# Optimization experiments

Measured on AMD Instinct MI355X. Metric: run time of the kernel, lower is better.

## Reference

```python
"""Hybrid decoder block: Hymba-style meta tokens, a Griffin-style gated parallel merge of RWKV-7 time mixing and FoX forgetting attention, then a SwiGLU FFN.

Inputs: x (BATCH, SEQ, D_MODEL) float32 plus learned parameters (per-layer tensors carry a leading DEPTH axis).
Output: (BATCH, SEQ, D_MODEL); the 16 prepended meta-token positions are dropped.
"""
import jax, jax.numpy as jnp
from jax import lax

D_MODEL = 2048
BATCH = 4
SEQ = 4096
DEPTH = 1

N_META = 16
HEAD_DIM = 64
RWKV_HEADS = 16
RWKV_WIDTH = RWKV_HEADS * HEAD_DIM
FOX_HEADS = 16
FOX_WIDTH = FOX_HEADS * HEAD_DIM
DECAY_LORA = 96
AAA_LORA = 96
GATE_LORA = 256
D_FF = -(-8 * D_MODEL // (3 * 256)) * 256
Q_BLOCK = 128
RMS_EPS = 1e-6
GN_EPS = 64e-5
ATTN_SCALE = HEAD_DIM ** -0.5

RWKV_SPLITS = (RWKV_WIDTH, 2 * RWKV_WIDTH, 3 * RWKV_WIDTH,
               3 * RWKV_WIDTH + DECAY_LORA, 3 * RWKV_WIDTH + DECAY_LORA + AAA_LORA)
RWKV_COLS = 3 * RWKV_WIDTH + DECAY_LORA + AAA_LORA + GATE_LORA
FOX_SPLITS = (FOX_WIDTH, 2 * FOX_WIDTH, 3 * FOX_WIDTH)
FOX_COLS = 3 * FOX_WIDTH + FOX_HEADS
N_IN = RWKV_COLS + FOX_COLS + 2 * D_MODEL


F32 = jnp.float32


def _rms(x, g):
    xf = x.astype(F32)
    xf = xf * lax.rsqrt(jnp.mean(xf * xf, axis=-1, keepdims=True) + RMS_EPS)
    return xf.astype(x.dtype) * g


def _wkv7_scan(r, w, k, v, a, b):
    B, L, H, N = r.shape

    def step(S, inp):
        r_t, w_t, k_t, v_t, a_t, b_t = inp
        sa = jnp.einsum('bhvk,bhk->bhv', S, a_t)
        S = (S * w_t[:, :, None, :] + sa[..., None] * b_t[:, :, None, :]
             + v_t[..., None] * k_t[:, :, None, :])
        return S, jnp.einsum('bhvk,bhk->bhv', S, r_t)

    xs = tuple(jnp.swapaxes(t, 0, 1) for t in (r, w, k, v, a, b))
    _, y = lax.scan(step, jnp.zeros((B, H, N, N), F32), xs)
    return jnp.swapaxes(y, 0, 1)


def _rwkv7(z, w0, w2, a0, a2, g2, k_k, k_a, r_k, gn_w, gn_b):
    B, L, _ = z.shape
    r, k, v, wd, ad, gd = jnp.split(z, RWKV_SPLITS, axis=-1)
    w_log = -jax.nn.softplus(-(w0 + jnp.tanh(wd) @ w2).astype(F32)) - 0.5
    decay = jnp.exp(-jnp.exp(w_log))
    a = jax.nn.sigmoid((a0 + ad @ a2).astype(F32))
    g = jax.nn.sigmoid(gd) @ g2
    heads = lambda t: t.reshape(B, L, RWKV_HEADS, HEAD_DIM)
    kk = heads((k * k_k).astype(F32))
    kk = kk / jnp.maximum(jnp.sqrt(jnp.sum(kk * kk, axis=-1, keepdims=True)), 1e-12)
    kf = k.astype(F32) * (1.0 + (a - 1.0) * k_a.astype(F32))
    rh, kh, vh, ah, dh = heads(r.astype(F32)), heads(kf), heads(v.astype(F32)), heads(a), heads(decay)
    y = _wkv7_scan(rh, dh, kh, vh, -kk, kk * ah)
    mu = jnp.mean(y, axis=-1, keepdims=True)
    var = jnp.mean(jnp.square(y - mu), axis=-1, keepdims=True)
    y = (y - mu) * lax.rsqrt(var + GN_EPS)
    y = y * gn_w.astype(F32).reshape(RWKV_HEADS, HEAD_DIM) + gn_b.astype(F32).reshape(RWKV_HEADS, HEAD_DIM)
    y = y + jnp.sum(rh * kh * r_k.astype(F32), axis=-1, keepdims=True) * vh
    return y.reshape(B, L, RWKV_WIDTH).astype(z.dtype) * g


def _fox(z, q_g, k_g, f_bias):
    B, L, _ = z.shape
    q, k, v, fl = jnp.split(z, FOX_SPLITS, axis=-1)
    q = _rms(q.reshape(B, L, FOX_HEADS, HEAD_DIM), q_g)
    k = _rms(k.reshape(B, L, FOX_HEADS, HEAD_DIM), k_g)
    v = v.reshape(B, L, FOX_HEADS, HEAD_DIM)
    log_f = jax.nn.log_sigmoid(fl.astype(F32) + f_bias.astype(F32))
    c = jnp.swapaxes(jnp.cumsum(log_f, axis=1), 1, 2)
    bounds = [(0, N_META)] + [(s, min(s + Q_BLOCK, L)) for s in range(N_META, L, Q_BLOCK)]
    outs = []
    for s, e in bounds:
        sc = jnp.einsum('bqhd,bkhd->bhqk', q[:, s:e], k[:, :e]).astype(F32) * ATTN_SCALE
        sc = sc + c[:, :, s:e, None] - c[:, :, None, :e]
        causal = jnp.arange(s, e)[:, None] >= jnp.arange(e)[None, :]
        p = jax.nn.softmax(jnp.where(causal, sc, -jnp.inf), axis=-1)
        outs.append(jnp.einsum('bhqk,bkhd->bqhd', p.astype(v.dtype), v[:, :e]))
    return jnp.concatenate(outs, axis=1).reshape(B, L, FOX_WIDTH)


def _layer(h, n1, w_in, mu, w0, w2, a0, a2, g2, k_k, k_a, r_k, gn_w, gn_b,
           q_g, k_g, f_bias, w_a, w_b, w_o, n2, w_gu, w_dn):
    xn = _rms(h, n1)
    proj = xn @ w_in
    z_rwkv, z_fox, z_gate = jnp.split(proj, (RWKV_COLS, RWKV_COLS + FOX_COLS), axis=-1)
    z_prev = jnp.pad(z_rwkv, ((0, 0), (1, 0), (0, 0)))[:, :-1]
    z_rwkv = z_rwkv + (z_prev - z_rwkv) * mu
    y_a = _rwkv7(z_rwkv, w0, w2, a0, a2, g2, k_k, k_a, r_k, gn_w, gn_b)
    y_b = _fox(z_fox, q_g, k_g, f_bias)
    gates = jax.nn.sigmoid(z_gate.astype(F32)).astype(h.dtype)
    g_a, g_b = jnp.split(gates, 2, axis=-1)
    merged = g_a * (y_a @ w_a) + g_b * (y_b @ w_b)
    h = h + merged @ w_o
    gate, up = jnp.split(_rms(h, n2) @ w_gu, 2, axis=-1)
    return h + (jax.nn.silu(gate) * up) @ w_dn


def setup_inputs(seed: int = 0) -> dict:
    key = jax.random.key(seed)
    ks = jax.random.split(key, 24)
    nrm = lambda k, shape, scale: jax.random.normal(k, shape, F32) * scale
    Dp = DEPTH
    return {
        'x': nrm(ks[0], (BATCH, SEQ, D_MODEL), 1.0),
        'meta_tokens': nrm(ks[1], (N_META, D_MODEL), 1.0),
        'norm1_g': 1.0 + nrm(ks[2], (Dp, D_MODEL), 0.05),
        'w_in': nrm(ks[3], (Dp, D_MODEL, N_IN), D_MODEL ** -0.5),
        'rwkv_mu': jax.random.uniform(ks[4], (Dp, RWKV_COLS), F32, 0.0, 1.0),
        'rwkv_w0': jax.random.uniform(ks[5], (Dp, RWKV_WIDTH), F32, -5.0, -1.0),
        'rwkv_w2': nrm(ks[6], (Dp, DECAY_LORA, RWKV_WIDTH), 0.5 * DECAY_LORA ** -0.5),
        'rwkv_a0': nrm(ks[7], (Dp, RWKV_WIDTH), 0.1),
        'rwkv_a2': nrm(ks[8], (Dp, AAA_LORA, RWKV_WIDTH), 0.5 * AAA_LORA ** -0.5),
        'rwkv_g2': nrm(ks[9], (Dp, GATE_LORA, RWKV_WIDTH), GATE_LORA ** -0.5),
        'rwkv_k_k': 0.85 + nrm(ks[10], (Dp, RWKV_WIDTH), 0.05),
        'rwkv_k_a': 1.0 + nrm(ks[11], (Dp, RWKV_WIDTH), 0.05),
        'rwkv_r_k': nrm(ks[12], (Dp, RWKV_HEADS, HEAD_DIM), 0.1),
        'rwkv_gn_w': 1.0 + nrm(ks[13], (Dp, RWKV_WIDTH), 0.05),
        'rwkv_gn_b': nrm(ks[14], (Dp, RWKV_WIDTH), 0.01),
        'fox_q_norm_g': 1.0 + nrm(ks[15], (Dp, HEAD_DIM), 0.05),
        'fox_k_norm_g': 1.0 + nrm(ks[16], (Dp, HEAD_DIM), 0.05),
        'fox_f_bias': jax.random.uniform(ks[17], (Dp, FOX_HEADS), F32, 1.0, 4.0),
        'w_branch_a': nrm(ks[18], (Dp, RWKV_WIDTH, D_MODEL), RWKV_WIDTH ** -0.5),
        'w_branch_b': nrm(ks[19], (Dp, FOX_WIDTH, D_MODEL), FOX_WIDTH ** -0.5),
        'w_o': nrm(ks[20], (Dp, D_MODEL, D_MODEL), D_MODEL ** -0.5),
        'norm2_g': 1.0 + nrm(ks[21], (Dp, D_MODEL), 0.05),
        'w_gate_up': nrm(ks[22], (Dp, D_MODEL, 2 * D_FF), D_MODEL ** -0.5),
        'w_down': nrm(ks[23], (Dp, D_FF, D_MODEL), D_FF ** -0.5),
    }


def reference(x, meta_tokens, norm1_g, w_in, rwkv_mu, rwkv_w0, rwkv_w2, rwkv_a0, rwkv_a2,
              rwkv_g2, rwkv_k_k, rwkv_k_a, rwkv_r_k, rwkv_gn_w, rwkv_gn_b, fox_q_norm_g,
              fox_k_norm_g, fox_f_bias, w_branch_a, w_branch_b, w_o, norm2_g, w_gate_up, w_down):
    B = x.shape[0]
    meta = jnp.broadcast_to(meta_tokens.astype(x.dtype)[None], (B, N_META, D_MODEL))
    h = jnp.concatenate([meta, x], axis=1)
    for l in range(DEPTH):
        h = _layer(h, norm1_g[l], w_in[l], rwkv_mu[l], rwkv_w0[l], rwkv_w2[l], rwkv_a0[l],
                   rwkv_a2[l], rwkv_g2[l], rwkv_k_k[l], rwkv_k_a[l], rwkv_r_k[l], rwkv_gn_w[l],
                   rwkv_gn_b[l], fox_q_norm_g[l], fox_k_norm_g[l], fox_f_bias[l], w_branch_a[l],
                   w_branch_b[l], w_o[l], norm2_g[l], w_gate_up[l], w_down[l])
    return h[:, N_META:]
```

## Files before the change

### kernel.hip

```cpp
#include <hip/hip_runtime.h>
#include <hip/hip_cooperative_groups.h>
#include <cstdio>
#include <cstdint>
namespace cg = cooperative_groups;
namespace pg8 {
#define PG8_LAS __attribute__((address_space(3)))
typedef unsigned short bf16_t;
typedef short bf16x8 __attribute__((ext_vector_type(8)));
typedef float f32x4 __attribute__((ext_vector_type(4)));
typedef unsigned u32x4 __attribute__((ext_vector_type(4)));
constexpr int BM = 256, BK = 64, HALF = 128, HTB = HALF * BK * 2  , STAGE_BYTES = 8 * HTB, NXCD = 8, WGM = 8;

__host__ __device__ __forceinline__ int lds_byte(int r, int c) { const int st = (r >> 4) * 2 + (c >> 5), rr = r & 15, cc = c & 31, ob = rr * 64 + cc * 2; return st * 1024 + (ob ^ (((ob >> 9) & 1) << 5)); }
__host__ __device__ __forceinline__ void stage_rc(int b, int& R, int& C) { const int st = b / 1024, sb = b % 1024, swz = sb ^ (((sb >> 9) & 1) << 5); R = (st >> 1) * 16 + swz / 64; C = (st & 1) * 32 + (swz % 64) / 2; }
__host__ __device__ __forceinline__ int perm32(int rho) { const int n = rho >> 4, i = rho & 15; return 8 * (i >> 2) + 4 * n + (i & 3); }

struct Unit { int pm, pn; };
struct Gemm { const bf16_t* A; const bf16_t* Bt; int M, N, K; };

struct StaticOrder {
    int nM, nN, nwg, G, c;
    __host__ __device__ void init(int M, int N, int G_, int c_) { nM = M / BM; nN = N / BM; nwg = nM * nN; G = G_; c = c_; }
    __host__ __device__ bool next(int i, Unit& u) const {
        const long L = (long)i * G + c; if (L >= nwg) return false;
// ... 126 lines not shown
#undef PG8_BAR
#undef PG8_SCHED
}
}

#define GAS __attribute__((address_space(1)))
#define LAS __attribute__((address_space(3)))
typedef unsigned short bf16;
typedef unsigned v4u __attribute__((ext_vector_type(4)));
typedef unsigned v2u __attribute__((ext_vector_type(2)));
typedef float f4 __attribute__((ext_vector_type(4)));
typedef float f2 __attribute__((ext_vector_type(2)));
typedef short bf16x8 __attribute__((ext_vector_type(8)));
typedef float f32x16 __attribute__((ext_vector_type(16)));
#define LDS_WAIT() asm volatile("s_waitcnt lgkmcnt(0)" ::: "memory")
__device__ __forceinline__ unsigned f2bf(float f) { unsigned u = __builtin_bit_cast(unsigned, f); return (u + 0x7fffu + ((u >> 16) & 1u)) >> 16; }
__device__ __forceinline__ unsigned pk2(float lo, float hi) { unsigned r; asm("v_cvt_pk_bf16_f32 %0, %1, %2" : "=v"(r) : "v"(lo), "v"(hi)); return r; }
__device__ __forceinline__ float bf2f(unsigned h) { return __uint_as_float(h << 16); }
__device__ __forceinline__ float bflo(unsigned w) { return __uint_as_float(w << 16); }
__device__ __forceinline__ float bfhi(unsigned w) { return __uint_as_float(w & 0xffff0000u); }
__device__ __forceinline__ float sigmoidf_(float x) { return __builtin_amdgcn_rcpf(1.f + __builtin_amdgcn_exp2f(-1.4426950408889634f * x)); }
__device__ __forceinline__ float wave_sum(float v) {
#pragma unroll
    for (int o = 1; o < 64; o <<= 1) v += __shfl_xor(v, o);
    return v;
}

constexpr int NWAVES = 8, NTHR = 512;
constexpr int DM = 2048, TR = 16384, TV = 16400, TP = 16640, SEQ = 4096, NBATCH = 4, NH = 16;
constexpr int N1 = 10752, ZRW = 3584, NLORA = 3072, KLORA = 512, DFF = 5632, NGU = 11264, NIN = 10704;
constexpr int KEROWS = 4160;
constexpr float C2 = 0.125f * 1.4426950408889634f;
constexpr float LOG2E = 1.4426950408889634f;
constexpr size_t MiB = (size_t)1 << 20;
constexpr size_t WS_CTL = 0, CTL_ZERO_BYTES = 192 * 1024, CTL_SSQ = 65536;
constexpr size_t WS_WIN = 1 * MiB, WS_WLORA = 43 * MiB, WS_WA = 46 * MiB, WS_WB = 50 * MiB, WS_WO = 54 * MiB, WS_WGU = 62 * MiB, WS_WDN = 106 * MiB;
constexpr size_t WS_XN = 128 * MiB, WS_U = 128 * MiB, WS_YA = 128 * MiB, WS_LA = 160 * MiB;
constexpr size_t WS_ZR = 193 * MiB, WS_MG = 193 * MiB, WS_XN2 = 257 * MiB;
constexpr size_t WS_Q = 307 * MiB, QKV_STRIDE_B = (size_t)TP * 1024 * 2, WS_K = WS_Q + QKV_STRIDE_B, WS_V = WS_K + QKV_STRIDE_B;
constexpr size_t WS_LW = WS_V + QKV_STRIDE_B;
constexpr size_t WS_LG = WS_LW + (size_t)TP * 1024 * 4;
constexpr size_t WS_LOGF = 502 * MiB;
constexpr size_t WS_KE = WS_LOGF + 5 * MiB / 4;
constexpr size_t WS_T1 = WS_K;
constexpr size_t WS_ACT = 321 * MiB;
constexpr size_t WS_END = WS_KE + (size_t)64 * KEROWS * 32;
static_assert(WS_END <= 512 * MiB && WS_LG + (size_t)TP * 1024 * 2 <= WS_LOGF && WS_T1 + (size_t)TR * 2048 * 4 <= WS_LOGF && WS_ACT + (size_t)TR * DFF * 2 <= WS_LOGF && WS_XN2 + (size_t)TR * 2048 * 2 <= WS_ACT, "ws map");
constexpr int LDS_BYTES = 147456;

namespace pg8 {
#define EPI_PACK8(v0, v1) ((u32x4){cvt_pk_bf16((v0)[0], (v0)[1]), cvt_pk_bf16((v0)[2], (v0)[3]), cvt_pk_bf16((v1)[0], (v1)[1]), cvt_pk_bf16((v1)[2], (v1)[3])})
__device__ __forceinline__ float sigm(float x) { return __builtin_amdgcn_rcpf(1.f + __builtin_amdgcn_exp2f(-1.4426950408889634f * x)); }
struct Epi1 { static constexpr bool PERM = true, AFTER_DRAIN = false;
    bf16_t* ZR; bf16_t* Q; bf16_t* G;
    __device__ __forceinline__ void operator()(const f32x4 (&acc)[2][2][4][2], const Unit& u, int wr, int wc, int fr, int fq) const {
        const int pn = u.pn; bf16_t* base; int ldc, colt; bool sig = false;
        if (pn < 14) { base = ZR; ldc = 3584; colt = pn * 256; }
        else if (pn < 26) { const int t = (pn - 14) >> 2; base = Q + (size_t)t * ((size_t)16640 * 1024); ldc = 1024; colt = ((pn - 14) & 3) * 256; }
        else { if (u.pm >= 64) return; base = G; ldc = 4096; colt = (pn - 26) * 256; sig = true; }
        const int row0 = u.pm * BM + wr * 64 + fr, col0 = colt + wc * 32 + 8 * fq;
#pragma unroll
        for (int ai = 0; ai < 2; ++ai)
#pragma unroll
            for (int m = 0; m < 4; ++m) { bf16_t* rowp = base + (size_t)(row0 + ai * HALF + m * 16) * ldc + col0;
#pragma unroll
                for (int bj = 0; bj < 2; ++bj) { f32x4 v0 = acc[ai][bj][m][0], v1 = acc[ai][bj][m][1];
                    if (sig) {
#pragma unroll
                        for (int e = 0; e < 4; ++e) { v0[e] = sigm(v0[e]); v1[e] = sigm(v1[e]); } }
                    *(u32x4*)(rowp + bj * HALF) = EPI_PACK8(v0, v1); } }
    }
};
struct EpiLora { static constexpr bool PERM = true, AFTER_DRAIN = false;
    const float* w0; const float* a0; float* LW; bf16_t* LA; bf16_t* LG; int mode;
    __device__ __forceinline__ void operator()(const f32x4 (&acc)[2][2][4][2], const Unit& u, int wr, int wc, int fr, int fq) const {
        const int colt = u.pn * 256;
        const int row0 = u.pm * BM + wr * 64 + fr, col0 = colt + wc * 32 + 8 * fq;
        f32x4 bv[2][2];
#pragma unroll
        for (int bj = 0; bj < 2; ++bj)
#pragma unroll
            for (int n = 0; n < 2; ++n) bv[bj][n] = mode == 0 ? *(const f32x4*)(w0 + col0 + bj * HALF + 4 * n) : (mode == 1 ? *(const f32x4*)(a0 + col0 + bj * HALF + 4 * n) : (f32x4){0.f, 0.f, 0.f, 0.f});
#pragma unroll
        for (int ai = 0; ai < 2; ++ai)
#pragma unroll
            for (int m = 0; m < 4; ++m) { const size_t ro = (size_t)(row0 + ai * HALF + m * 16) * 1024 + col0;
#pragma unroll
                for (int bj = 0; bj < 2; ++bj) { f32x4 v0 = acc[ai][bj][m][0] + bv[bj][0], v1 = acc[ai][bj][m][1] + bv[bj][1];
                    if (mode == 0) {
#pragma unroll
                        for (int e = 0; e < 4; ++e) { v0[e] = __builtin_amdgcn_exp2f(-0.60653066f * 1.4426950408889634f * sigm(v0[e])); v1[e] = __builtin_amdgcn_exp2f(-0.60653066f * 1.4426950408889634f * sigm(v1[e])); }
                        *(f32x4*)(LW + ro + bj * HALF) = v0; *(f32x4*)(LW + ro + bj * HALF + 4) = v1;
                    } else if (mode == 1) {
#pragma unroll
                        for (int e = 0; e < 4; ++e) { v0[e] = sigm(v0[e]); v1[e] = sigm(v1[e]); }
                        *(u32x4*)(LA + ro + bj * HALF) = EPI_PACK8(v0, v1);
                    } else { *(u32x4*)(LG + ro + bj * HALF) = EPI_PACK8(v0, v1); } } }
    }
};
__device__ __forceinline__ void unpack8(const u32x4 w, float (&g)[8]) {
#pragma unroll
    for (int e = 0; e < 4; ++e) { g[2 * e] = __uint_as_float(w[e] << 16); g[2 * e + 1] = __uint_as_float(w[e] & 0xffff0000u); }
}
struct EpiB { static constexpr bool PERM = true, AFTER_DRAIN = false;
    const bf16_t* G; bf16_t* T1;
    __device__ __forceinline__ void operator()(const f32x4 (&acc)[2][2][4][2], const Unit& u, int wr, int wc, int fr, int fq) const {
        const int row0 = u.pm * BM + wr * 64 + fr, col0 = u.pn * BM + wc * 32 + 8 * fq;
#pragma unroll
        for (int ai = 0; ai < 2; ++ai)
// ... 64 lines not shown
    }
};
struct EpiDN { static constexpr bool PERM = true, AFTER_DRAIN = false;
    float* out;
    __device__ __forceinline__ void operator()(const f32x4 (&acc)[2][2][4][2], const Unit& u, int wr, int wc, int fr, int fq) const {
        const int row0 = u.pm * BM + wr * 64 + fr, col0 = u.pn * BM + wc * 32 + 8 * fq;
#pragma unroll
        for (int ai = 0; ai < 2; ++ai)
#pragma unroll
            for (int m = 0; m < 4; ++m) { const size_t r = (size_t)(row0 + ai * HALF + m * 16);
#pragma unroll
                for (int bj = 0; bj < 2; ++bj) { float* p = out + r * 2048 + col0 + bj * HALF;
                    const f32x4 h0 = *(const f32x4*)p + acc[ai][bj][m][0], h1 = *(const f32x4*)(p + 4) + acc[ai][bj][m][1];
                    *(f32x4*)p = h0; *(f32x4*)(p + 4) = h1; } }
    }
};
}

__device__ __forceinline__ void transpose_item(const float* W, int N, int K, bf16* WT, int src_col0, int dst_row0, int ncols, int kb, int nb, LAS float* scr, int lane) {
    const int k0 = 64 * kb, n0 = 32 * nb, kr = lane >> 3, c4 = lane & 7; const bool nv = (n0 + 4 * c4) < ncols;
    const float* src = W + (size_t)(k0 + kr) * N + src_col0 + n0 + 4 * c4;
    f4 v[8];
#pragma unroll
    for (int i = 0; i < 8; ++i) v[i] = nv ? *(const f4*)(src + (size_t)(8 * i) * N) : (f4){0.f, 0.f, 0.f, 0.f};
#pragma unroll
    for (int i = 0; i < 8; ++i) { LAS float* d = scr + (8 * i + kr) * 33 + 4 * c4; d[0] = v[i].x; d[1] = v[i].y; d[2] = v[i].z; d[3] = v[i].w; }
    LDS_WAIT(); asm volatile("" ::: "memory");
    const int c = lane & 7;
#pragma unroll
    for (int j = 0; j < 4; ++j) { const int n = (lane >> 3) + 8 * j; const LAS float* s = scr + (8 * c) * 33 + n;
        v4u o; o.x = pk2(s[0 * 33], s[1 * 33]); o.y = pk2(s[2 * 33], s[3 * 33]); o.z = pk2(s[4 * 33], s[5 * 33]); o.w = pk2(s[6 * 33], s[7 * 33]);
        if (n0 + n < ncols) *(v4u*)(WT + (size_t)(dst_row0 + n0 + n) * K + k0 + 8 * c) = o; }
    LDS_WAIT(); asm volatile("" ::: "memory");
}

struct Ptrs {
    const float *x, *meta, *n1, *w_in, *mu, *w0, *w2, *a0, *a2, *g2, *k_k, *k_a, *r_k, *gn_w, *gn_b, *q_g, *k_g, *f_bias, *w_a, *w_b, *w_o, *n2, *w_gu, *w_dn;
    float* out; unsigned char* ws;
};

template <bool LATE> __device__ __forceinline__ void p0_prologue(const Ptrs& P, LAS unsigned char* lds, int tid, int bi, int nb) {
    const int lane = tid & 63, wave = tid >> 6;
    LAS float* scr = (LAS float*)(lds + wave * 16384);
    const int gw = bi * NWAVES + wave, NGW = nb * NWAVES;
    bf16* WIN = (bf16*)(P.ws + WS_WIN); bf16* WA = (bf16*)(P.ws + WS_WA); bf16* WB = (bf16*)(P.ws + WS_WB); bf16* WO = (bf16*)(P.ws + WS_WO);
    bf16* WGU = (bf16*)(P.ws + WS_WGU); bf16* WDN = (bf16*)(P.ws + WS_WDN); bf16* WL = (bf16*)(P.ws + WS_WLORA); bf16* XN = (bf16*)(P.ws + WS_XN);
    constexpr int I0 = 32 * 110, I1 = 32 * 1, I2 = 32 * 96, I3 = 32 * 128, I4 = 16 * 64, I5 = 16 * 64, I6 = 32 * 64, I7 = 88 * 128, I8 = 88 * 64;
    constexpr int NITEMS = I0 + I1 + I2 + I3 + I4 + I5 + I6 + I7 + I8;
    constexpr int NEARLY = I0 + I1 + I2 + I3;
    for (int it = (LATE ? NEARLY : 0) + gw; it < (LATE ? NITEMS : NEARLY); it += NGW) {
        int r = it;
        if (r < I0) { transpose_item(P.w_in, NIN, 2048, WIN, 0, 0, 3520, r / 110, r % 110, scr, lane); continue; } r -= I0;
        if (r < I1) { transpose_item(P.w_in, NIN, 2048, WIN, 6592, 3520, 16, r, 0, scr, lane); continue; } r -= I1;
        if (r < I2) { transpose_item(P.w_in, NIN, 2048, WIN, 3520, 3584, 3072, r / 96, r % 96, scr, lane); continue; } r -= I2;
        if (r < I3) { transpose_item(P.w_in, NIN, 2048, WIN, 6608, 6656, 4096, r / 128, r % 128, scr, lane); continue; } r -= I3;
        if (r < I4) { transpose_item(P.w_a, 2048, 1024, WA, 0, 0, 2048, r / 64, r % 64, scr, lane); continue; } r -= I4;
        if (r < I5) { transpose_item(P.w_b, 2048, 1024, WB, 0, 0, 2048, r / 64, r % 64, scr, lane); continue; } r -= I5;
        if (r < I6) { transpose_item(P.w_o, 2048, 2048, WO, 0, 0, 2048, r / 64, r % 64, scr, lane); continue; } r -= I6;
        if (r < I7) { const int seg = r / 128, rem = r % 128, q = seg >> 1, bj = seg & 1;
            transpose_item(P.w_gu, NGU, 2048, WGU, bj * DFF + 128 * q, 256 * q + 128 * bj, 128, rem / 4, rem % 4, scr, lane); continue; } r -= I7;
        transpose_item(P.w_dn, 2048, DFF, WDN, 0, 0, 2048, r / 64, r % 64, scr, lane);
    }
    if (LATE) return;
    for (int t = gw; t < TP; t += NGW) {
        bf16* orow = XN + (size_t)t * DM;
        if (t >= TV) {
#pragma unroll
            for (int j = 0; j < 4; ++j) *(v4u*)(orow + 8 * (lane + 64 * j)) = (v4u){0u, 0u, 0u, 0u};
            continue; }
        const float* src = (t < TR) ? P.x + (size_t)t * DM : P.meta + (size_t)(t - TR) * DM;
        f4 v[8]; float ss = 0.f;
#pragma unroll
        for (int j = 0; j < 8; ++j) { v[j] = *(const f4*)(src + 4 * (lane + 64 * j)); ss += (v[j].x * v[j].x + v[j].y * v[j].y) + (v[j].z * v[j].z + v[j].w * v[j].w); }
        const float rstd = 1.0f / sqrtf(wave_sum(ss) * (1.0f / DM) + 1e-6f);
#pragma unroll
        for (int j = 0; j < 8; ++j) { const f4 g = *(const f4*)(P.n1 + 4 * (lane + 64 * j));
            *(v2u*)(orow + 4 * (lane + 64 * j)) = (v2u){pk2(v[j].x * rstd * g.x, v[j].y * rstd * g.y), pk2(v[j].z * rstd * g.z, v[j].w * rstd * g.w)}; }
    }
    const int gt = blockIdx.x * NTHR + tid, NGT = gridDim.x * NTHR;
    for (int idx = gt; idx < 16384; idx += NGT) { const int n = idx & 1023, c = idx >> 10; float v[8];
#pragma unroll
        for (int e = 0; e < 8; ++e) { const int k = 8 * c + e; v[e] = k < 96 ? P.w2[(size_t)k * 1024 + n] : 0.f; }
        *(v4u*)(WL + (size_t)n * 128 + 8 * c) = (v4u){pk2(v[0], v[1]), pk2(v[2], v[3]), pk2(v[4], v[5]), pk2(v[6], v[7])}; }
    for (int idx = gt; idx < 16384; idx += NGT) { const int n = idx & 1023, c = idx >> 10; float v[8];
#pragma unroll
        for (int e = 0; e < 8; ++e) { const int k = 8 * c + e; v[e] = k < 96 ? P.a2[(size_t)k * 1024 + n] : 0.f; }
        *(v4u*)(WL + 131072 + (size_t)n * 128 + 8 * c) = (v4u){pk2(v[0], v[1]), pk2(v[2], v[3]), pk2(v[4], v[5]), pk2(v[6], v[7])}; }
    for (int idx = gt; idx < 32768; idx += NGT) { const int n = idx & 1023, c = idx >> 10; float v[8];
#pragma unroll
        for (int e = 0; e < 8; ++e) { const int k = 8 * c + e; v[e] = P.g2[(size_t)k * 1024 + n]; }
        *(v4u*)(WL + 262144 + (size_t)n * 256 + 8 * c) = (v4u){pk2(v[0], v[1]), pk2(v[2], v[3]), pk2(v[4], v[5]), pk2(v[6], v[7])}; }
    for (int idx = gt; idx < 48 * 256; idx += NGT) *(v4u*)(WIN + (size_t)(3536 + idx / 256) * 2048 + 8 * (idx % 256)) = (v4u){0u, 0u, 0u, 0u};
}

__device__ __forceinline__ void p2a_prep(const Ptrs& P, int tid) {
    const int lane = tid & 63, wave = tid >> 6;
    const int gw = blockIdx.x * NWAVES + wave, NGW = gridDim.x * NWAVES;
    const bf16* ZR = (const bf16*)(P.ws + WS_ZR); bf16* U = (bf16*)(P.ws + WS_U); bf16* Q = (bf16*)(P.ws + WS_Q); bf16* K = (bf16*)(P.ws + WS_K);
    float* LOGF = (float*)(P.ws + WS_LOGF);
    for (int t = gw; t < TP; t += NGW) {
        bf16* u1 = U + (size_t)t * 128; bf16* u2 = U + (size_t)TP * 128 + (size_t)t * 128; bf16* u3 = U + (size_t)TP * 256 + (size_t)t * 256;
        if (t >= TV) { if (lane < 16) { *(v4u*)(u1 + 8 * lane) = (v4u){0u, 0u, 0u, 0u}; *(v4u*)(u2 + 8 * lane) = (v4u){0u, 0u, 0u, 0u}; } if (lane < 32) *(v4u*)(u3 + 8 * lane) = (v4u){0u, 0u, 0u, 0u}; continue; }
        const int tp = (t < TR) ? ((t & (SEQ - 1)) ? t - 1 : TV - 1) : (t > TR ? t - 1 : -1);
        const bf16* z = ZR + (size_t)t * ZRW; const bf16* zp = ZR + (size_t)(tp < 0 ? 0 : tp) * ZRW;
        if (lane < 56) {
            const int c8 = 8 * lane; float zc[8], zq[8], o[8];
            { const v4u a = *(const v4u*)(z + 3072 + c8); const v4u b_ = tp < 0 ? (v4u){0u, 0u, 0u, 0u} : *(const v4u*)(zp + 3072 + c8);
#pragma unroll
              for (int e = 0; e < 4; ++e) { zc[2 * e] = bflo(a[e]); zc[2 * e + 1] = bfhi(a[e]); zq[2 * e] = bflo(b_[e]); zq[2 * e + 1] = bfhi(b_[e]); } }
            const f4 m0 = *(const f4*)(P.mu + 3072 + c8), m1 = *(const f4*)(P.mu + 3072 + c8 + 4); const float mu8[8] = {m0.x, m0.y, m0.z, m0.w, m1.x, m1.y, m1.z, m1.w};
#pragma unroll
            for (int e = 0; e < 8; ++e) { const float zs = zc[e] + (zq[e] - zc[e]) * mu8[e];
                if (c8 < 96) { const float ex = __builtin_amdgcn_exp2f(2.f * LOG2E * zs); o[e] = 1.f - 2.f * __builtin_amdgcn_rcpf(ex + 1.f); }
                else if (c8 < 192) o[e] = zs;
                else o[e] = sigmoidf_(zs); }
            bf16* dst = c8 < 96 ? u1 + c8 : (c8 < 192 ? u2 + (c8 - 96) : u3 + (c8 - 192));
            *(v4u*)dst = (v4u){pk2(o[0], o[1]), pk2(o[2], o[3]), pk2(o[4], o[5]), pk2(o[6], o[7])};
        } else { bf16* dst = (lane < 60 ? u1 : u2) + 96 + 8 * (lane & 3); *(v4u*)dst = (v4u){0u, 0u, 0u, 0u}; }
        if (lane < 16) { const float xx = bf2f(z[3520 + lane]) + P.f_bias[lane];
            LOGF[(size_t)t * 16 + lane] = fminf(xx, 0.f) - log1pf(__expf(-fabsf(xx))); }
#pragma unroll
        for (int which = 0; which < 2; ++which) {
            bf16* row = (which ? K : Q) + (size_t)t * 1024 + 16 * lane; const float* g = (which ? P.k_g : P.q_g) + 16 * (lane & 3);
            const v4u w0 = *(const v4u*)row, w1 = *(const v4u*)(row + 8); float v[16];
#pragma unroll
            for (int e = 0; e < 4; ++e) { v[2 * e] = bflo(w0[e]); v[2 * e + 1] = bfhi(w0[e]); v[8 + 2 * e] = bflo(w1[e]); v[8 + 2 * e + 1] = bfhi(w1[e]); }
            float ss = 0.f;
#pragma unroll
            for (int e = 0; e < 16; ++e) ss += v[e] * v[e];
            ss += __shfl_xor(ss, 1); ss += __shfl_xor(ss, 2);
            const float rs = (1.0f / sqrtf(ss * (1.0f / 64.0f) + 1e-6f)) * (which ? 1.0f : C2);
#pragma unroll
            for (int e = 0; e < 16; ++e) v[e] = v[e] * rs * g[e];
            *(v4u*)row = (v4u){pk2(v[0], v[1]), pk2(v[2], v[3]), pk2(v[4], v[5]), pk2(v[6], v[7])};
            *(v4u*)(row + 8) = (v4u){pk2(v[8], v[9]), pk2(v[10], v[11]), pk2(v[12], v[13]), pk2(v[14], v[15])};
        }
    }
}

__device__ __forceinline__ v4u split3(float x) { const unsigned h = f2bf(x); const float r1 = x - bf2f(h); const unsigned m = f2bf(r1); const float r2 = r1 - bf2f(m); const unsigned l = f2bf(r2);
    return (v4u){h | (m << 16), l, 0u, 0u}; }
__device__ __forceinline__ void p2b_cumsum(const Ptrs& P, int bh, LAS unsigned char* lds, int tid) {
    const int b = bh >> 4, h = bh & 15;
    const float* LOGF = (const float*)(P.ws + WS_LOGF); bf16* KE = (bf16*)(P.ws + WS_KE) + (size_t)bh * KEROWS * 16;
    LAS float* sc = (LAS float*)lds;
    float v[8]; float s = 0.f;
#pragma unroll
    for (int j = 0; j < 8; ++j) { s += LOGF[((size_t)b * SEQ + 8 * tid + j) * 16 + h]; v[j] = s; }
    sc[tid] = s; __syncthreads();
    for (int o = 1; o < NTHR; o <<= 1) { const float add = tid >= o ? sc[tid - o] : 0.f; __syncthreads(); sc[tid] += add; __syncthreads(); }
    const float off = sc[tid] - s;
#pragma unroll
    for (int j = 0; j < 8; ++j) { bf16* e = KE + (size_t)(64 + 8 * tid + j) * 16; *(v4u*)e = split3(-(off + v[j]) * LOG2E); *(v4u*)(e + 8) = (v4u){0u, 0u, 0u, 0u}; }
    if (tid < 64) { float kb = -30000.f;
        if (tid < 16) { float c15 = 0.f, cj = 0.f; for (int m = 0; m < 16; ++m) { const float lf = LOGF[(size_t)(TR + m) * 16 + h]; c15 += lf; if (m <= tid) cj += lf; } kb = (c15 - cj) * LOG2E; }
        bf16* e = KE + (size_t)tid * 16; *(v4u*)e = split3(kb); *(v4u*)(e + 8) = (v4u){0u, 0u, 0u, 0u}; }
    __syncthreads();
}

template <int CTRL> __device__ __forceinline__ float dppf(float v) { return __uint_as_float((unsigned)__builtin_amdgcn_update_dpp(0, (int)__float_as_uint(v), CTRL, 0xF, 0xF, true)); }
__device__ __forceinline__ float red8(float v) { v += dppf<0xB1>(v); v += dppf<0x4E>(v); v += dppf<0x141>(v); return v; }
__device__ __forceinline__ float red16(float v) { v += dppf<0xB1>(v); v += dppf<0x4E>(v); v += dppf<0x141>(v); v += dppf<0x140>(v); return v; }
constexpr int SC_T = 32, SC_ARR = SC_T * 64, SC_BUF = 6 * SC_ARR;
__device__ __forceinline__ void unpk8(const v4u w, float (&o)[8]) {
#pragma unroll
    for (int e = 0; e < 4; ++e) { o[2 * e] = bflo(w[e]); o[2 * e + 1] = bfhi(w[e]); }
}
#define SC_BAR() do { asm volatile("s_waitcnt lgkmcnt(0)" ::: "memory"); __builtin_amdgcn_s_barrier(); asm volatile("" ::: "memory"); } while (0)
constexpr int CS_XA = 0, CS_XB = 4608, CS_XK = 9216, CS_XR = 13824;
constexpr int CS_TB = 18432, CS_TK = 23552, CS_TV = 28672;
constexpr int CS_DEC = 33792, CS_WT = 41984, CS_GL = 42240;
constexpr int CS_GA = 46336, CS_GB = 48896, CS_GK = 51456;
constexpr int CS_SS = 54016, CS_RH = 63232, CS_UT = 72448, CS_YS = 77568;
constexpr int CS_FLG = 43008;
constexpr int CS_GSV = 137216;
constexpr int CS_RKS = 136960;
constexpr int CS_PRM = 134912;
constexpr int CS_OP2 = 101120;
constexpr int CS_LP = 85760, CS_LT = 98560;
__device__ __forceinline__ f32x16 mfma32(bf16x8 a, bf16x8 b, f32x16 c) { return __builtin_amdgcn_mfma_f32_32x32x16_bf16(a, b, c, 0, 0, 0); }
__device__ __forceinline__ int crow(int r, int hi) { return (r & 3) + 8 * (r >> 2) + 4 * hi; }
__device__ __forceinline__ void p3_scanc(const Ptrs& P, int bh, LAS unsigned char* lds, int tid) {
    const int lane = tid & 63, wid = __builtin_amdgcn_readfirstlane(tid >> 6), b = bh >> 4, h = bh & 15, n = lane & 31, hi = lane >> 5;
    const bf16* ZR = (const bf16*)(P.ws + WS_ZR); const float* LW = (const float*)(P.ws + WS_LW); const bf16* LA = (const bf16*)(P.ws + WS_LA); const bf16* LG = (const bf16*)(P.ws + WS_LG);
    bf16* YA = (bf16*)(P.ws + WS_YA);
    constexpr int NSTEP = 16 + SEQ, NCH = (NSTEP + 31) / 32;
    constexpr int OPB = 33792;
    const bool prep = wid >= 4;
    const int t2 = tid & 255, sl = t2 >> 3, cgp = t2 & 7, c0 = h * 64 + 8 * cgp, pw = (wid & 3), q8 = lane >> 3;
// ... 288 lines not shown
    nloc = mine > 0u ? mine : 1u; nx = cnt > 0u ? cnt : 1u;
}

__device__ __forceinline__ void xcd_barrier(const XcdBarrier& b) {
    asm volatile("s_waitcnt vmcnt(0)" ::: "memory");
    __syncthreads();
    if (threadIdx.x == 0) {
        unsigned* bar = b.bar;
        __builtin_amdgcn_s_waitcnt(0);
        unsigned nloc = b.st[0], nx = b.st[1];
        if (nloc == 0u) { xcd_barrier_complete(bar, b.x, nloc, nx); b.st[0] = nloc; b.st[1] = nx; }
        const unsigned old = xb_add(&bar[XB_XSUB(b.x)], 1u);
        const unsigned gen = old / nloc;
        if (old + 1u == (gen + 1u) * nloc) {
            __builtin_amdgcn_fence(__ATOMIC_RELEASE, "agent");
            asm volatile("s_waitcnt vmcnt(0)" ::: "memory");
            const unsigned og = xb_add(&bar[XB_TOP], 1u);
            const unsigned tg = og / nx;
            if (og + 1u == (tg + 1u) * nx) xb_add(&bar[XB_TOPGEN], 1u);
            else XB_SPIN(xb_ld(&bar[XB_TOPGEN]) == tg, bar);
            __builtin_amdgcn_fence(__ATOMIC_ACQUIRE, "agent");
            xb_add(&bar[XB_XGEN(b.x)], 1u);
            asm volatile("s_waitcnt vmcnt(0)" ::: "memory");
        } else {
            XB_SPIN(xb_ld(&bar[XB_XGEN(b.x)]) == gen, bar);
            __builtin_amdgcn_fence(__ATOMIC_ACQUIRE, "agent");
            asm volatile("s_waitcnt vmcnt(0)" ::: "memory");
        }
    }
    __syncthreads();
}

struct Args { const float* in[24]; float* out; unsigned char* ws; };
__global__ void __launch_bounds__(NTHR, 2) fwd_megakernel(Args args) {
    extern __shared__ __attribute__((aligned(16))) unsigned char lds_raw[];
    cg::grid_group grid = cg::this_grid();
    LAS unsigned char* lds = (LAS unsigned char*)lds_raw;
    const int tid = threadIdx.x, G = gridDim.x;
    Ptrs P;
    P.x = args.in[0]; P.meta = args.in[1]; P.n1 = args.in[2]; P.w_in = args.in[3]; P.mu = args.in[4]; P.w0 = args.in[5]; P.w2 = args.in[6]; P.a0 = args.in[7]; P.a2 = args.in[8];
    P.g2 = args.in[9]; P.k_k = args.in[10]; P.k_a = args.in[11]; P.r_k = args.in[12]; P.gn_w = args.in[13]; P.gn_b = args.in[14]; P.q_g = args.in[15]; P.k_g = args.in[16];
    P.f_bias = args.in[17]; P.w_a = args.in[18]; P.w_b = args.in[19]; P.w_o = args.in[20]; P.n2 = args.in[21]; P.w_gu = args.in[22]; P.w_dn = args.in[23];
    P.out = args.out; P.ws = args.ws;
    unsigned char* ws = args.ws;
    typedef pg8::bf16_t pb;
    volatile LAS unsigned* bst = (volatile LAS unsigned*)(lds + LDS_BYTES - 64);
    if (tid < 2) bst[tid] = 0u;
    __syncthreads();
    const XcdBarrier xbar = xcd_barrier_post((unsigned*)(ws + WS_CTL) + 1024, bst);
    p0_prologue<false>(P, lds, tid, (int)blockIdx.x, G);
    xcd_barrier(xbar);
    if (G == 0x7fffffff) grid.sync();
    { pg8::Gemm g{(const pb*)(ws + WS_XN), (const pb*)(ws + WS_WIN), TP, N1, DM}; pg8::StaticOrder S; S.init(TP, N1, G, (int)blockIdx.x);
      pg8::Epi1 E{(pb*)(ws + WS_ZR), (pb*)(ws + WS_Q), (pb*)args.out};
      pg8::gemm_phase<pg8::Epi1, pg8::StaticOrder, true, true>(lds, g, S, E); }
    xcd_barrier(xbar);
    p2a_prep(P, tid);
    xcd_barrier(xbar);
#pragma unroll 1
    for (int j = 0; j < 3; ++j) {
      pg8::Gemm g{(const pb*)(ws + WS_U) + (size_t)TP * 128 * j, (const pb*)(ws + WS_WLORA) + 131072 * j, TP, 1024, j == 2 ? 256 : 128}; pg8::StaticOrder S; S.init(TP, 1024, G, (int)((blockIdx.x + 64u * j) % (unsigned)G));
      pg8::EpiLora E{P.w0, P.a0, (float*)(ws + WS_LW), (pb*)(ws + WS_LA), (pb*)(ws + WS_LG), j};
      pg8::gemm_phase<pg8::EpiLora, pg8::StaticOrder, true, true>(lds, g, S, E);
      __syncthreads(); }
    if (G == 256) { if (blockIdx.x >= 192) p2b_cumsum(P, (int)blockIdx.x - 192, lds, tid); }
    else for (int bh = blockIdx.x; bh < 64; bh += G) p2b_cumsum(P, bh, lds, tid);
    xcd_barrier(xbar);
    for (int bh = blockIdx.x; bh < 64; bh += G) p3_scanc(P, bh, lds, tid);
    unsigned* ctr = (unsigned*)(ws + WS_CTL); unsigned* adone = ctr + 8192; unsigned* efail = ctr + 8256;
    { LAS unsigned* slot = (LAS unsigned*)(lds + 2 * AT_BUF); unsigned nprev = 0u;
      for (;;) {
          if (tid == 0) { if (nprev) __hip_atomic_fetch_add(adone, nprev, __ATOMIC_RELAXED, __HIP_MEMORY_SCOPE_AGENT); *slot = atomicAdd(ctr, 1u); }
          __syncthreads();
          const unsigned u = *slot;
          __syncthreads();
          if (u >= 1024u) break;
          attn_unit(P, (int)(u & 63u), 15 - (int)(u >> 6), lds, tid);
          asm volatile("s_waitcnt vmcnt(0)" ::: "memory"); __syncthreads();
          nprev = 1u;
      } }
    if (G <= 64) p0_prologue<true>(P, lds, tid, (int)blockIdx.x, G);
    else if (blockIdx.x >= 64) p0_prologue<true>(P, lds, tid, (int)blockIdx.x - 64, G - 64);
    if (G == 256 && blockIdx.x >= 64) {
        LAS unsigned* okw = (LAS unsigned*)(lds + 2 * AT_BUF);
        __syncthreads();
        if (tid == 0) { unsigned ok = 0u;
            for (int it = 0; it < 4000; ++it) { if (__hip_atomic_load(adone, __ATOMIC_RELAXED, __HIP_MEMORY_SCOPE_AGENT) >= 1024u) { ok = 1u; break; } __builtin_amdgcn_s_sleep(16); }
            if (!ok) __hip_atomic_fetch_add(efail, 1u, __ATOMIC_RELAXED, __HIP_MEMORY_SCOPE_AGENT);
            *okw = ok; }
        __syncthreads();
        const unsigned ok = *okw;
        __syncthreads();
        if (ok) {
            __builtin_amdgcn_fence(__ATOMIC_ACQUIRE, "agent");
            pg8::Gemm g{(const pb*)(ws + WS_Q), (const pb*)(ws + WS_WB), TR, DM, 1024}; pg8::StaticOrder S; S.init(TR, DM, 192, (int)blockIdx.x - 64);
            pg8::EpiB E{(const pb*)args.out, (pb*)(ws + WS_K)};
            pg8::gemm_phase<pg8::EpiB, pg8::StaticOrder, true, true>(lds, g, S, E);
        }
    }
    xcd_barrier(xbar);
    if (G != 256 || __hip_atomic_load(efail, __ATOMIC_RELAXED, __HIP_MEMORY_SCOPE_AGENT) != 0u) {
      pg8::Gemm g{(const pb*)(ws + WS_Q), (const pb*)(ws + WS_WB), TR, DM, 1024}; pg8::StaticOrder S; S.init(TR, DM, G, (int)blockIdx.x);
      pg8::EpiB E{(const pb*)args.out, (pb*)(ws + WS_K)};
      pg8::gemm_phase<pg8::EpiB, pg8::StaticOrder, true, true>(lds, g, S, E);
      xcd_barrier(xbar); }
    { pg8::Gemm g{(const pb*)(ws + WS_YA), (const pb*)(ws + WS_WA), TR, DM, 1024}; pg8::StaticOrder S; S.init(TR, DM, G, (int)blockIdx.x);
      pg8::EpiA E{(const pb*)args.out, (const pb*)(ws + WS_K), (pb*)(ws + WS_MG)};
// ... 36 lines not shown
```

Baseline: 2.482 ms.

## Fuse FoX q/k RMSNorm into the input GEMM epilogue

The per-head RMS normalization of the FoX q and k projections moves into the first GEMM's epilogue, removing a separate read-modify-write pass over Q and K in the prep phase. The w_in columns for q/k are permuted during the weight transpose so that each wave's accumulator fragments cover one whole 64-wide head. The sum of squares is then reduced with permlane swaps instead of shuffles. This saves global traffic for Q and K but adds epilogue work and depends on the column permutation being exactly right.

```diff
diff --git a/kernel.hip b/kernel.hip
--- a/kernel.hip
+++ b/kernel.hip
@@ -202,9 +202,28 @@
 #define EPI_PACK8(v0, v1) ((u32x4){cvt_pk_bf16((v0)[0], (v0)[1]), cvt_pk_bf16((v0)[2], (v0)[3]), cvt_pk_bf16((v1)[0], (v1)[1]), cvt_pk_bf16((v1)[2], (v1)[3])})
 __device__ __forceinline__ float sigm(float x) { return __builtin_amdgcn_rcpf(1.f + __builtin_amdgcn_exp2f(-1.4426950408889634f * x)); }
 struct Epi1 { static constexpr bool PERM = true, AFTER_DRAIN = false;
-    bf16_t* ZR; bf16_t* Q; bf16_t* G;
+    bf16_t* ZR; bf16_t* Q; bf16_t* G; const float* q_g; const float* k_g;
     __device__ __forceinline__ void operator()(const f32x4 (&acc)[2][2][4][2], const Unit& u, int wr, int wc, int fr, int fq) const {
         const int pn = u.pn; bf16_t* base; int ldc, colt; bool sig = false;
+        if (pn >= 14 && pn < 22) {
+            const int t = (pn - 14) >> 2; bf16_t* b0 = Q + (size_t)t * ((size_t)16640 * 1024) + ((pn - 14) & 3) * 256 + 64 * wc + 8 * fq; const float* gp = (t ? k_g : q_g) + 8 * fq;
+            const f32x4 g00 = *(const f32x4*)gp, g01 = *(const f32x4*)(gp + 4), g10 = *(const f32x4*)(gp + 32), g11 = *(const f32x4*)(gp + 36);
+            const int row0 = u.pm * BM + wr * 64 + fr;
+#pragma unroll
+            for (int ai = 0; ai < 2; ++ai)
+#pragma unroll
+                for (int m = 0; m < 4; ++m) { float ss = 0.f;
+#pragma unroll
+                    for (int bj = 0; bj < 2; ++bj)
+#pragma unroll
+                        for (int n = 0; n < 2; ++n) { const f32x4 x = acc[ai][bj][m][n]; ss += (x[0] * x[0] + x[1] * x[1]) + (x[2] * x[2] + x[3] * x[3]); }
+                    { auto r16 = __builtin_amdgcn_permlane16_swap(__float_as_uint(ss), __float_as_uint(ss), false, false); ss = __uint_as_float(r16[0]) + __uint_as_float(r16[1]);
+                      auto r32 = __builtin_amdgcn_permlane32_swap(__float_as_uint(ss), __float_as_uint(ss), false, false); ss = __uint_as_float(r32[0]) + __uint_as_float(r32[1]); }
+                    const float rs = (1.0f / sqrtf(ss * (1.0f / 64.0f) + 1e-6f)) * (t ? 1.0f : ::C2);
+                    bf16_t* rowp = b0 + (size_t)(row0 + ai * HALF + m * 16) * 1024;
+                    const f32x4 a0 = acc[ai][0][m][0] * rs * g00, a1 = acc[ai][0][m][1] * rs * g01, c0 = acc[ai][1][m][0] * rs * g10, c1 = acc[ai][1][m][1] * rs * g11;
+                    *(u32x4*)rowp = EPI_PACK8(a0, a1); *(u32x4*)(rowp + 32) = EPI_PACK8(c0, c1); }
+            return; }
         if (pn < 14) { base = ZR; ldc = 3584; colt = pn * 256; }
         else if (pn < 26) { const int t = (pn - 14) >> 2; base = Q + (size_t)t * ((size_t)16640 * 1024); ldc = 1024; colt = ((pn - 14) & 3) * 256; }
         else { if (u.pm >= 64) return; base = G; ldc = 4096; colt = (pn - 26) * 256; sig = true; }
@@ -375,7 +394,9 @@
         int r = it;
         if (r < I0) { transpose_item(P.w_in, NIN, 2048, WIN, 0, 0, 3520, r / 110, r % 110, scr, lane); continue; } r -= I0;
         if (r < I1) { transpose_item(P.w_in, NIN, 2048, WIN, 6592, 3520, 16, r, 0, scr, lane); continue; } r -= I1;
-        if (r < I2) { transpose_item(P.w_in, NIN, 2048, WIN, 3520, 3584, 3072, r / 96, r % 96, scr, lane); continue; } r -= I2;
+        if (r < I2) { const int kb_ = r / 96, nb_ = r % 96; int dnb_ = nb_;
+            if (nb_ < 64) { const int w_ = nb_ & 7; dnb_ = (nb_ & ~7) + 4 * (w_ & 1) + (w_ >> 1); }
+            transpose_item(P.w_in, NIN, 2048, WIN, 3520 + 32 * nb_, 3584 + 32 * dnb_, 32, kb_, 0, scr, lane); continue; } r -= I2;
         if (r < I3) { transpose_item(P.w_in, NIN, 2048, WIN, 6608, 6656, 4096, r / 128, r % 128, scr, lane); continue; } r -= I3;
         if (r < I4) { transpose_item(P.w_a, 2048, 1024, WA, 0, 0, 2048, r / 64, r % 64, scr, lane); continue; } r -= I4;
         if (r < I5) { transpose_item(P.w_b, 2048, 1024, WB, 0, 0, 2048, r / 64, r % 64, scr, lane); continue; } r -= I5;
@@ -442,22 +463,6 @@
         } else { bf16* dst = (lane < 60 ? u1 : u2) + 96 + 8 * (lane & 3); *(v4u*)dst = (v4u){0u, 0u, 0u, 0u}; }
         if (lane < 16) { const float xx = bf2f(z[3520 + lane]) + P.f_bias[lane];
             LOGF[(size_t)t * 16 + lane] = fminf(xx, 0.f) - log1pf(__expf(-fabsf(xx))); }
-#pragma unroll
-        for (int which = 0; which < 2; ++which) {
-            bf16* row = (which ? K : Q) + (size_t)t * 1024 + 16 * lane; const float* g = (which ? P.k_g : P.q_g) + 16 * (lane & 3);
-            const v4u w0 = *(const v4u*)row, w1 = *(const v4u*)(row + 8); float v[16];
-#pragma unroll
-            for (int e = 0; e < 4; ++e) { v[2 * e] = bflo(w0[e]); v[2 * e + 1] = bfhi(w0[e]); v[8 + 2 * e] = bflo(w1[e]); v[8 + 2 * e + 1] = bfhi(w1[e]); }
-            float ss = 0.f;
-#pragma unroll
-            for (int e = 0; e < 16; ++e) ss += v[e] * v[e];
-            ss += __shfl_xor(ss, 1); ss += __shfl_xor(ss, 2);
-            const float rs = (1.0f / sqrtf(ss * (1.0f / 64.0f) + 1e-6f)) * (which ? 1.0f : C2);
-#pragma unroll
-            for (int e = 0; e < 16; ++e) v[e] = v[e] * rs * g[e];
-            *(v4u*)row = (v4u){pk2(v[0], v[1]), pk2(v[2], v[3]), pk2(v[4], v[5]), pk2(v[6], v[7])};
-            *(v4u*)(row + 8) = (v4u){pk2(v[8], v[9]), pk2(v[10], v[11]), pk2(v[12], v[13]), pk2(v[14], v[15])};
-        }
     }
 }
 
@@ -852,7 +857,7 @@
     xcd_barrier(xbar);
     if (G == 0x7fffffff) grid.sync();
     { pg8::Gemm g{(const pb*)(ws + WS_XN), (const pb*)(ws + WS_WIN), TP, N1, DM}; pg8::StaticOrder S; S.init(TP, N1, G, (int)blockIdx.x);
-      pg8::Epi1 E{(pb*)(ws + WS_ZR), (pb*)(ws + WS_Q), (pb*)args.out};
+      pg8::Epi1 E{(pb*)(ws + WS_ZR), (pb*)(ws + WS_Q), (pb*)args.out, P.q_g, P.k_g};
       pg8::gemm_phase<pg8::Epi1, pg8::StaticOrder, true, true>(lds, g, S, E); }
     xcd_barrier(xbar);
     p2a_prep(P, tid);
```

New measurement: 2.459 ms. No clear change (-0.9%).
